# Optimization experiments

Hardware: AMD Instinct MI355X
Metric: run time of the kernel (lower is better)

Reference implementation:

```python
"""Hybrid decoder trunk: DEPTH layers of [adaLN-modulated RMSNorm -> parallel head groups (chunked causal gMLP spatial gating | multi-head latent attention with decoupled rotary key) -> concat -> output projection -> gated residual] followed by [adaLN-modulated RMSNorm -> squared-ReLU MLP -> gated residual], then a final RMSNorm.

Inputs:  x (BATCH, SEQ, D_MODEL) float32, c (BATCH, D_MODEL) float32, positions (BATCH, SEQ) int32, plus per-layer parameters stacked on a leading DEPTH axis.
Output:  (BATCH, SEQ, D_MODEL).
"""
import jax, jax.numpy as jnp
from jax import lax

D_MODEL = 1024
BATCH = 16
SEQ = 2048
DEPTH = 2

D_MIX = D_MODEL
D_GMLP = D_MIX // 2
D_MLA = D_MIX - D_GMLP
GMLP_GROUPS = 8
GMLP_GROUP_DIM = D_GMLP // GMLP_GROUPS
CHUNK = 128
MLA_HEADS = 8
QK_NOPE_DIM = 64
QK_ROPE_DIM = 32
V_HEAD_DIM = D_MLA // MLA_HEADS
Q_RANK = D_MODEL // 4
KV_RANK = D_MODEL // 8
ROPE_THETA = 10000.0
Q_BLOCK = 128
D_FF = 4 * D_MODEL
N_MOD = 6
EPS = 1e-6
D_IN = 2 * D_GMLP + Q_RANK + KV_RANK + QK_ROPE_DIM


def rmsnorm(x, g):
    xf = x.astype(jnp.float32)
    y = xf * lax.rsqrt(jnp.mean(xf * xf, axis=-1, keepdims=True) + EPS)
    return (y * g.astype(jnp.float32)).astype(x.dtype)


def layernorm_noaffine(x):
    xf = x.astype(jnp.float32)
    mu = jnp.mean(xf, axis=-1, keepdims=True)
    d = xf - mu
    y = d * lax.rsqrt(jnp.mean(d * d, axis=-1, keepdims=True) + EPS)
    return y.astype(x.dtype)


def rope_tables(positions, dim):
    freqs = ROPE_THETA ** (-jnp.arange(0, dim, 2, dtype=jnp.float32) / dim)
    ang = positions.astype(jnp.float32)[..., None] * freqs
    return jnp.cos(ang), jnp.sin(ang)


def apply_rope(x, cos, sin):
    half = x.shape[-1] // 2
    x1, x2 = x[..., :half], x[..., half:]
    cos = cos.astype(x.dtype)
    sin = sin.astype(x.dtype)
    return jnp.concatenate([x1 * cos - x2 * sin, x1 * sin + x2 * cos], axis=-1)


def gmlp_mixer(u, v, w_s, b_s):
    """Chunked causal spatial gating: u * (W_s v + b) within each 128-position chunk.
    u, v: (B,S,G,Dg); w_s: (G,CHUNK,CHUNK); b_s: (G,CHUNK)."""
    B, S, G, Dg = u.shape
    n_chunks = S // CHUNK
    u = jax.nn.gelu(u)
    v = layernorm_noaffine(jax.nn.gelu(v))
    causal = jnp.tril(jnp.ones((CHUNK, CHUNK), dtype=bool))
    w = jnp.where(causal[None], w_s, 0.0)
    vc = v.reshape(B, n_chunks, CHUNK, G, Dg)
    mixed = jnp.einsum('gts,bcsgd->bctgd', w, vc) + b_s.T[None, None, :, :, None]
    return u * mixed.reshape(B, S, G, Dg)


def mla_mixer(q_lat, kv_lat, k_rope_raw, cos, sin, g_q, g_kv, w_uq, w_ukv):
    """Multi-head latent attention with decoupled rotary key, causal.
    q_lat (B,S,Q_RANK), kv_lat (B,S,KV_RANK), k_rope_raw (B,S,QK_ROPE_DIM)."""
    B, S, _ = q_lat.shape
    c_q = rmsnorm(q_lat, g_q)
    q = (c_q @ w_uq).reshape(B, S, MLA_HEADS, QK_NOPE_DIM + QK_ROPE_DIM)
    q_nope, q_rope = q[..., :QK_NOPE_DIM], q[..., QK_NOPE_DIM:]
    q_rope = apply_rope(q_rope, cos[:, :, None, :], sin[:, :, None, :])
    c_kv = rmsnorm(kv_lat, g_kv)
    kv = (c_kv @ w_ukv).reshape(B, S, MLA_HEADS, QK_NOPE_DIM + V_HEAD_DIM)
    k_nope, v = kv[..., :QK_NOPE_DIM], kv[..., QK_NOPE_DIM:]
    k_rope = apply_rope(k_rope_raw, cos, sin)
    scale = (QK_NOPE_DIM + QK_ROPE_DIM) ** -0.5
    outs = []
    for i in range(S // Q_BLOCK):
        q0 = i * Q_BLOCK
        kend = q0 + Q_BLOCK
        s = (jnp.einsum('bqhd,bkhd->bhqk', q_nope[:, q0:kend], k_nope[:, :kend])
             + jnp.einsum('bqhr,bkr->bhqk', q_rope[:, q0:kend], k_rope[:, :kend]))
        s = s.astype(jnp.float32) * scale
        qpos = q0 + jnp.arange(Q_BLOCK)
        kpos = jnp.arange(kend)
        s = jnp.where(kpos[None, :] <= qpos[:, None], s, -1e30)
        p = jax.nn.softmax(s, axis=-1).astype(v.dtype)
        outs.append(jnp.einsum('bhqk,bkhd->bqhd', p, v[:, :kend]))
    o = jnp.concatenate(outs, axis=1)
    return o.reshape(B, S, MLA_HEADS * V_HEAD_DIM)


def setup_inputs(seed: int = 0) -> dict:
    key = jax.random.key(seed)
    ks = jax.random.split(key, 24)
    f32 = jnp.float32

    def nrm(k, shape, scale):
        return jax.random.normal(k, shape, f32) * scale

    def gain(k, shape):
        return 1.0 + 0.02 * jax.random.normal(k, shape, f32)

    x = jax.random.normal(ks[0], (BATCH, SEQ, D_MODEL), f32)
    c = jax.random.normal(ks[1], (BATCH, D_MODEL), f32)
    offset = jax.random.randint(ks[2], (BATCH, 1), 0, 1024, dtype=jnp.int32)
    positions = offset + jnp.arange(SEQ, dtype=jnp.int32)[None, :]
    return {
        "x": x,
        "c": c,
        "positions": positions,
        "w_ada": nrm(ks[3], (DEPTH, D_MODEL, N_MOD * D_MODEL), 0.02),
        "b_ada": nrm(ks[4], (DEPTH, N_MOD * D_MODEL), 0.01),
        "norm_mix_g": gain(ks[5], (DEPTH, D_MODEL)),
        "w_in": nrm(ks[6], (DEPTH, D_MODEL, D_IN), D_MODEL ** -0.5),
        "gmlp_ws": nrm(ks[7], (DEPTH, GMLP_GROUPS, CHUNK, CHUNK), CHUNK ** -0.5),
        "gmlp_bs": gain(ks[8], (DEPTH, GMLP_GROUPS, CHUNK)),
        "mla_q_norm_g": gain(ks[9], (DEPTH, Q_RANK)),
        "mla_kv_norm_g": gain(ks[10], (DEPTH, KV_RANK)),
        "mla_w_uq": nrm(ks[11], (DEPTH, Q_RANK, MLA_HEADS * (QK_NOPE_DIM + QK_ROPE_DIM)), Q_RANK ** -0.5),
        "mla_w_ukv": nrm(ks[12], (DEPTH, KV_RANK, MLA_HEADS * (QK_NOPE_DIM + V_HEAD_DIM)), KV_RANK ** -0.5),
        "out_norm_gmlp_g": gain(ks[13], (DEPTH, D_GMLP)),
        "out_norm_mla_g": gain(ks[14], (DEPTH, D_MLA)),
        "w_out": nrm(ks[15], (DEPTH, D_MIX, D_MODEL), D_MIX ** -0.5),
        "norm_ffn_g": gain(ks[16], (DEPTH, D_MODEL)),
        "w_ff1": nrm(ks[17], (DEPTH, D_MODEL, D_FF), D_MODEL ** -0.5),
        "w_ff2": nrm(ks[18], (DEPTH, D_FF, D_MODEL), D_FF ** -0.5),
        "final_norm_g": gain(ks[19], (D_MODEL,)),
    }


def reference(x, c, positions, w_ada, b_ada, norm_mix_g, w_in, gmlp_ws, gmlp_bs,
              mla_q_norm_g, mla_kv_norm_g, mla_w_uq, mla_w_ukv, out_norm_gmlp_g,
              out_norm_mla_g, w_out, norm_ffn_g, w_ff1, w_ff2, final_norm_g):
    B, S, _ = x.shape
    cos, sin = rope_tables(positions, QK_ROPE_DIM)
    c_act = jax.nn.silu(c)
    split_pts = [D_GMLP, 2 * D_GMLP, 2 * D_GMLP + Q_RANK, 2 * D_GMLP + Q_RANK + KV_RANK]
    for l in range(DEPTH):
        mod = c_act @ w_ada[l] + b_ada[l]
        shift1, scale1, gate1, shift2, scale2, gate2 = jnp.split(mod[:, None, :], N_MOD, axis=-1)

        h = rmsnorm(x, norm_mix_g[l]) * (1.0 + scale1) + shift1
        z = h @ w_in[l]
        u, v, q_lat, kv_lat, k_rope_raw = jnp.split(z, split_pts, axis=-1)
        y_g = gmlp_mixer(u.reshape(B, S, GMLP_GROUPS, GMLP_GROUP_DIM),
                         v.reshape(B, S, GMLP_GROUPS, GMLP_GROUP_DIM),
                         gmlp_ws[l], gmlp_bs[l]).reshape(B, S, D_GMLP)
        y_a = mla_mixer(q_lat, kv_lat, k_rope_raw, cos, sin, mla_q_norm_g[l],
                        mla_kv_norm_g[l], mla_w_uq[l], mla_w_ukv[l])
        y = jnp.concatenate([rmsnorm(y_g, out_norm_gmlp_g[l]), rmsnorm(y_a, out_norm_mla_g[l])], axis=-1)
        x = x + gate1 * (y @ w_out[l])

        h = rmsnorm(x, norm_ffn_g[l]) * (1.0 + scale2) + shift2
        f = jnp.square(jax.nn.relu(h @ w_ff1[l])) @ w_ff2[l]
        x = x + gate2 * f
    return rmsnorm(x, final_norm_g)
```

## Files before the change

kernel.hip:

```cpp
#include <hip/hip_runtime.h>
#include <cstdint>
#include <cstdio>
#include <cmath>

typedef unsigned short bf16_t;
typedef short bf16x8 __attribute__((ext_vector_type(8)));
typedef float f32x4 __attribute__((ext_vector_type(4)));

constexpr int DM = 1024, NB = 16, SEQ = 2048, DEPTH = 2, T = NB * SEQ;
constexpr int DG = 512, NGRP = 8, GD = 64, CHUNK = 128, NH = 8, NOPE = 64, ROPE = 32, VD = 64;
constexpr int QR = 256, KVR = 128, DFF = 4096, DIN = 1440, NMOD = 6 * DM;
constexpr int NIN = 1536;
constexpr int NUP = 1792, KUP = 384;
constexpr float EPS = 1e-6f;
constexpr float QSCALE = 0.10206207261596577f * 1.4426950408889634f;

constexpr size_t MiB = 1u << 20;
constexpr size_t WS_CTL = 0;
constexpr size_t WS_MOD = 1 * MiB;
constexpr size_t WS_SHW1 = 2 * MiB;
constexpr size_t WS_GM1 = 2 * MiB + 512 * 1024;
constexpr size_t WS_GM2 = 2 * MiB + 768 * 1024;
constexpr size_t WS_SHW2 = 3 * MiB;
constexpr size_t WS_ROPE = 4 * MiB;
// ... 708 lines not shown
    AT_DMA(0, 0); AT_DMA(1, SLOTB);
    float mhat = 0.f, l_reg = 0.f; f32x16 o[2]; o[0] = f32x16{}; o[1] = f32x16{};
    const int qrel = wid * 32 + r32;
    int sl_cur = 0, sl_nn = 2 * SLOTB;
    AT_LAS const char* kp0 = shm + hi * 1024 + r32 * 16;
    AT_LAS const char* vp0 = shm + VOFF + ((lane >> 4) & 1) * 32 + (lane & 3) * 8 + (4 * hi + ((lane & 15) >> 2)) * 64;
    for (int t = 0; t < NT; ++t) {
        if (t + 1 < NT) { AT_WAIT_BAR(3); } else { AT_WAIT_BAR(0); }
        if (t + 2 < NT) AT_DMA(t + 2, sl_nn);
        const int jb = t - (NT - 4);
        if (jb <= (wid >> 1)) {
            f32x16 p0, p1;
            { AT_LAS const char* kb = kp0 + sl_cur;
#pragma unroll
              for (int d0 = 0; d0 < 6; ++d0) {
                const bf16x8 b0 = *(AT_LAS const bf16x8*)(kb + d0 * 2048), b1 = *(AT_LAS const bf16x8*)(kb + d0 * 2048 + 512);
                if (d0 == 0) { p0 = __builtin_amdgcn_mfma_f32_32x32x16_bf16(b0, qr[0], f32x16{}, 0, 0, 0); p1 = __builtin_amdgcn_mfma_f32_32x32x16_bf16(b1, qr[0], f32x16{}, 0, 0, 0); }
                else { p0 = __builtin_amdgcn_mfma_f32_32x32x16_bf16(b0, qr[d0], p0, 0, 0, 0); p1 = __builtin_amdgcn_mfma_f32_32x32x16_bf16(b1, qr[d0], p1, 0, 0, 0); } } }
            if (jb >= 0) { const int kb = 64 * jb + 4 * hi;
#pragma unroll
                for (int r = 0; r < 16; ++r) { const int kv = kb + (r & 3) + 8 * (r >> 2); if (kv > qrel) p0[r] = -INFINITY; if (kv + 32 > qrel) p1[r] = -INFINITY; } }
            float rm = fmaxf(p0[0], p1[0]);
#pragma unroll
            for (int r = 1; r < 16; ++r) rm = fmaxf(rm, fmaxf(p0[r], p1[r]));
            { auto rr = __builtin_amdgcn_permlane32_swap(__float_as_uint(rm), __float_as_uint(rm), false, false); rm = fmaxf(__uint_as_float(rr[0]), __uint_as_float(rr[1])); }
            const float grow = rm - mhat;
            if (t == 0 || __any(grow > (float)THRL)) {
                const float dl = (t == 0) ? rm : fmaxf(grow, 0.f); const float f = (t == 0) ? 0.f : __builtin_amdgcn_exp2f(-dl);
                mhat = (t == 0) ? rm : mhat + dl; l_reg *= f;
                if (t > 0) { if (hi == 0) wsf[r32] = f; asm volatile("s_waitcnt lgkmcnt(0)" ::: "memory");
#pragma unroll
                    for (int r = 0; r < 16; ++r) { const float fr_ = wsf[crow(r, hi)]; o[0][r] *= fr_; o[1][r] *= fr_; } }
            }
            float sacc = 0.f;
#pragma unroll
            for (int r = 0; r < 16; ++r) { p0[r] = __builtin_amdgcn_exp2f(p0[r] - mhat); p1[r] = __builtin_amdgcn_exp2f(p1[r] - mhat); sacc += p0[r] + p1[r]; }
            l_reg += sacc;
            u32x4 pw0, pw1, pw2, pw3;
#define AT_PK(P, B) pg8::cvt_pk_bf16(P[B], P[B + 1])
            pw0 = (u32x4){AT_PK(p0, 0), AT_PK(p0, 2), AT_PK(p0, 4), AT_PK(p0, 6)}; pw1 = (u32x4){AT_PK(p0, 8), AT_PK(p0, 10), AT_PK(p0, 12), AT_PK(p0, 14)};
            pw2 = (u32x4){AT_PK(p1, 0), AT_PK(p1, 2), AT_PK(p1, 4), AT_PK(p1, 6)}; pw3 = (u32x4){AT_PK(p1, 8), AT_PK(p1, 10), AT_PK(p1, 12), AT_PK(p1, 14)};
#undef AT_PK
            AT_LAS const char* vp = vp0 + sl_cur;
#pragma unroll
            for (int d0 = 0; d0 < 2; ++d0) { s16x4 lo[4], hh[4];
#pragma unroll
                for (int ks = 0; ks < 4; ++ks) { lo[ks] = vtr(vp + d0 * 4096 + ks * 1024); hh[ks] = vtr(vp + d0 * 4096 + ks * 1024 + 512); }
#define AT_VF(k) (bf16x8){lo[k][0], lo[k][1], lo[k][2], lo[k][3], hh[k][0], hh[k][1], hh[k][2], hh[k][3]}
                o[d0] = __builtin_amdgcn_mfma_f32_32x32x16_bf16(__builtin_bit_cast(bf16x8, pw0), AT_VF(0), o[d0], 0, 0, 0);
                o[d0] = __builtin_amdgcn_mfma_f32_32x32x16_bf16(__builtin_bit_cast(bf16x8, pw1), AT_VF(1), o[d0], 0, 0, 0);
                o[d0] = __builtin_amdgcn_mfma_f32_32x32x16_bf16(__builtin_bit_cast(bf16x8, pw2), AT_VF(2), o[d0], 0, 0, 0);
                o[d0] = __builtin_amdgcn_mfma_f32_32x32x16_bf16(__builtin_bit_cast(bf16x8, pw3), AT_VF(3), o[d0], 0, 0, 0);
#undef AT_VF
            }
        }
        sl_cur = (sl_cur == 2 * SLOTB) ? 0 : sl_cur + SLOTB; sl_nn = (sl_nn == 2 * SLOTB) ? 0 : sl_nn + SLOTB;
    }
    { auto rr = __builtin_amdgcn_permlane32_swap(__float_as_uint(l_reg), __float_as_uint(l_reg), false, false); l_reg = __uint_as_float(rr[0]) + __uint_as_float(rr[1]); }
    if (hi == 0) wsf[32 + r32] = __builtin_amdgcn_rcpf(l_reg);
    asm volatile("s_waitcnt lgkmcnt(0)" ::: "memory");
    AT_LAS char* stg = shm + LDS_OST + wid * (32 * OROW);
#pragma unroll
    for (int r = 0; r < 16; ++r) { const int orow = crow(r, hi); const float rl = wsf[32 + orow];
        *(AT_LAS float*)(stg + orow * OROW + r32 * 4) = o[0][r] * rl; *(AT_LAS float*)(stg + orow * OROW + 128 + r32 * 4) = o[1][r] * rl; }
    asm volatile("s_waitcnt lgkmcnt(0)" ::: "memory");
    { const int row = lane >> 1, half = lane & 1; const size_t grow = rowbase + q0 + wid * 32 + row; float ss = 0.f;
      const float* gp = goa + h * 64 + half * 32; bf16_t* yp = Y + grow * DM + 512 + h * 64 + half * 32;
#pragma unroll
      for (int i = 0; i < 4; ++i) { const f32x4 a = *(AT_LAS const f32x4*)(stg + row * OROW + half * 128 + i * 32), c = *(AT_LAS const f32x4*)(stg + row * OROW + half * 128 + i * 32 + 16);
          ss += pg8::hsq4(a) + pg8::hsq4(c);
          *(u32x4*)(yp + i * 8) = pg8::pack8(a * *(const f32x4*)(gp + i * 8), c * *(const f32x4*)(gp + i * 8 + 4)); }
      ss += swz_xor1(ss); if (half == 0) ssqy[grow * 16 + 8 + h] = ss; }
    asm volatile("s_waitcnt lgkmcnt(0)\n\ts_barrier" ::: "memory");
#undef AT_DMA
}
__device__ __forceinline__ void attn_phase(AT_LAS char* lds, int wid0, int vcu, const bf16_t* Q, const bf16_t* KN, const bf16_t* KR, const bf16_t* V, const float* goa, bf16_t* Y, float* ssqy) {
    const int bh = vcu >> 1, s = vcu & 1;
    for (int i = 0; i < 4; ++i) { const int qb = (i == 0) ? s : (i == 1) ? 7 - s : (i == 2) ? 2 + s : 5 - s;
        attn_unit<8>(bh >> 3, bh & 7, qb, Q, KN, KR, V, goa, Y, ssqy, lds, wid0); }
}
}

constexpr int NWAVES = 8;
constexpr int RING_BYTES = 131072;
constexpr int LDSCTL_OFF = 135168, MISC_OFF = LDSCTL_OFF + 320;
constexpr int LDS_BYTES = 147456;
static_assert(att::LDS_BYTES <= LDSCTL_OFF, "attention scratch below the control words");
constexpr int CW_BAR = 4096;
constexpr size_t CTL_ZERO_BYTES = 64 * 1024;

#define GAS __attribute__((address_space(1)))
#define LAS __attribute__((address_space(3)))
typedef GAS unsigned gu32;
#define RLX_AGENT __ATOMIC_RELAXED, __HIP_MEMORY_SCOPE_AGENT
#define XB_TMO      128
#define XB_XCNT(j)  (256  + 64 * (j))
#define XB_XSUB(j)  (1280 + 64 * (j))
#define XB_XGEN(j)  (2304 + 64 * (j))
#define XB_TOP      3328
#define XB_TOPGEN   3392
#define XCD_BAR_WORDS 3456
#define XB_SPIN_CAP (1u << 18)
__device__ __forceinline__ unsigned xb_ld(unsigned* p)              { return __hip_atomic_load(p, __ATOMIC_RELAXED, __HIP_MEMORY_SCOPE_AGENT); }
__device__ __forceinline__ unsigned xb_add(unsigned* p, unsigned v) { return __hip_atomic_fetch_add(p, v, __ATOMIC_RELAXED, __HIP_MEMORY_SCOPE_AGENT); }
__device__ __forceinline__ unsigned xb_xcc_id() { return (unsigned)__builtin_amdgcn_s_getreg((3 << 11) | 20) & 0xFu; }
#define XB_SPIN(cond, bar) do { unsigned _sp = 0; while (cond) { __builtin_amdgcn_s_sleep(1); \
    if ((++_sp & 255u) == 0u) { if (xb_ld(&(bar)[XB_TMO])) break; if (_sp > XB_SPIN_CAP) { atomicAdd(&(bar)[XB_TMO], 1u); break; } } } } while (0)
struct XcdBarrier { unsigned* bar; unsigned x; volatile LAS unsigned* st; };
__device__ __forceinline__ XcdBarrier xcd_barrier_post(unsigned* bar, volatile LAS unsigned* st) {
    XcdBarrier b; b.bar = bar; b.x = xb_xcc_id(); b.st = st;
    if (threadIdx.x == 0) (void)xb_add(&bar[XB_XCNT(b.x)], 1u);
    return b;
}
__device__ __forceinline__ void xcd_barrier_complete(unsigned* bar, unsigned x, unsigned& nloc, unsigned& nx) {
    const unsigned G = gridDim.x * gridDim.y * gridDim.z;
    unsigned sum, cnt, mine, sp = 0u;
    for (;;) {
        sum = 0u; cnt = 0u; mine = 0u;
#pragma unroll
        for (unsigned j = 0; j < 16; ++j) { const unsigned c = xb_ld(&bar[XB_XCNT(j)]); sum += c; cnt += (c > 0u) ? 1u : 0u; mine = (j == x) ? c : mine; }
        if (sum == G) break;
        __builtin_amdgcn_s_sleep(1);
        if ((++sp & 255u) == 0u) { if (xb_ld(&bar[XB_TMO])) break; if (sp > XB_SPIN_CAP) { atomicAdd(&bar[XB_TMO], 1u); break; } }
    }
    nloc = mine > 0u ? mine : 1u; nx = cnt > 0u ? cnt : 1u;
}
__device__ __forceinline__ void xcd_barrier(const XcdBarrier& b, int wid0) {
    asm volatile("s_waitcnt vmcnt(0)" ::: "memory");
    __syncthreads();
    if (wid0 == 0 && lane_id() == 0) {
        unsigned* bar = b.bar;
        __builtin_amdgcn_s_waitcnt(0);
        unsigned nloc = b.st[0], nx = b.st[1];
        if (nloc == 0u) { xcd_barrier_complete(bar, b.x, nloc, nx); b.st[0] = nloc; b.st[1] = nx; }
        const unsigned old = xb_add(&bar[XB_XSUB(b.x)], 1u);
        const unsigned gen = old / nloc;
        if (old + 1u == (gen + 1u) * nloc) {
            __builtin_amdgcn_fence(__ATOMIC_RELEASE, "agent");
            asm volatile("s_waitcnt vmcnt(0)" ::: "memory");
            const unsigned og = xb_add(&bar[XB_TOP], 1u);
            const unsigned tg = og / nx;
            if (og + 1u == (tg + 1u) * nx) xb_add(&bar[XB_TOPGEN], 1u);
            else XB_SPIN(xb_ld(&bar[XB_TOPGEN]) == tg, bar);
            __builtin_amdgcn_fence(__ATOMIC_ACQUIRE, "agent");
            xb_add(&bar[XB_XGEN(b.x)], 1u);
            asm volatile("s_waitcnt vmcnt(0)" ::: "memory");
        } else {
            XB_SPIN(xb_ld(&bar[XB_XGEN(b.x)]) == gen, bar);
            __builtin_amdgcn_fence(__ATOMIC_ACQUIRE, "agent");
            asm volatile("s_waitcnt vmcnt(0)" ::: "memory");
        }
    }
    __syncthreads();
}

#ifndef DBG_ONLY
#define DBG_K(i) (k == (i))
#else
#define DBG_K(i) (k == (i) && (i) == DBG_ONLY)
#endif
constexpr int PH_P0A = 0, PH_P0B = 1, PH_L0 = 2, PH_PER_LAYER = 7, PH_FINAL = PH_L0 + DEPTH * PH_PER_LAYER, PH_END = PH_FINAL + 1;
struct Args { const void* in[20]; float* out; unsigned char* ws; int ph_lo, ph_hi; };

__global__ void __launch_bounds__(NWAVES * 64, 2) mk_fwd(Args args) {
    extern __shared__ __attribute__((aligned(16))) unsigned char lds[];
    LAS unsigned char* L = (LAS unsigned char*)lds;
    volatile LAS unsigned* MISC = (volatile LAS unsigned*)(L + MISC_OFF);
    const int tid = threadIdx.x; const int wid0 = __builtin_amdgcn_readfirstlane(tid >> 6);
    const int G = gridDim.x, bx = blockIdx.x, vcu = (G % 8 == 0) ? (bx % 8) * (G / 8) + bx / 8 : bx;
    unsigned char* ws0 = args.ws;
    for (int u = tid; u < (LDS_BYTES - LDSCTL_OFF) / 4; u += NWAVES * 64) ((LAS unsigned*)(L + LDSCTL_OFF))[u] = 0u;
    __syncthreads();
    XcdBarrier bar; bar.bar = (unsigned*)(ws0 + WS_CTL) + CW_BAR; bar.x = 0; bar.st = nullptr;
    if (args.ph_hi - args.ph_lo > 1) bar = xcd_barrier_post((unsigned*)(ws0 + WS_CTL) + CW_BAR, MISC + 8);

    for (int ph = args.ph_lo; ph < args.ph_hi; ++ph) {
        int zi = 0; asm volatile("" : "+s"(zi));
        unsigned char* ws = args.ws + zi; float* out = args.out + zi;
#define INP(i) ((const float*)args.in[(i) + zi])
        const float* x = INP(0);
        float* MOD = (float*)(ws + WS_MOD); float* SHW1 = (float*)(ws + WS_SHW1); float* SHW2 = (float*)(ws + WS_SHW2); float* RT = (float*)(ws + WS_ROPE);
        float* GM1 = (float*)(ws + WS_GM1); float* GM2 = (float*)(ws + WS_GM2);
        float* SSQ1 = (float*)(ws + WS_SSQ1); float* SSQ2 = (float*)(ws + WS_SSQ2); float* SSQY = (float*)(ws + WS_SSQY); float* SSQQ = (float*)(ws + WS_SSQQ);
        bf16_t* GW = (bf16_t*)(ws + WS_GW); bf16_t* A = (bf16_t*)(ws + WS_A); bf16_t* U = (bf16_t*)(ws + WS_U); bf16_t* VN = (bf16_t*)(ws + WS_VN);
        bf16_t* CQKV = (bf16_t*)(ws + WS_CQKV); bf16_t* KR = (bf16_t*)(ws + WS_KR); bf16_t* Q = (bf16_t*)(ws + WS_Q); bf16_t* KN = (bf16_t*)(ws + WS_KN); bf16_t* V = (bf16_t*)(ws + WS_V);
        bf16_t* Y = (bf16_t*)(ws + WS_Y); bf16_t* H = (bf16_t*)(ws + WS_H);
        if (ph >= PH_L0 && ph < PH_FINAL) {
            const int l = (ph - PH_L0) / PH_PER_LAYER, k = (ph - PH_L0) % PH_PER_LAYER;
            const bf16_t* Wl = (const bf16_t*)(ws + WS_W + (size_t)l * WL_STRIDE);
            const float* modl = MOD + (size_t)l * NB * NMOD;
            if (DBG_K(0)) {
                pg8::Gemm g{A, (const bf16_t*)((const unsigned char*)Wl + WL_IN), T, NIN, DM}; pg8::StaticOrder S; S.init(T, NIN, G, bx);
                pg8::EpiIn E{SSQ1, SHW1 + (size_t)l * NB * NIN, INP(9) + l * QR, INP(10) + l * KVR, RT, U, VN, CQKV, KR, SSQQ};
                pg8::gemm_phase<pg8::EpiIn, pg8::StaticOrder, true, true>(L, g, S, E, wid0);
            } else if (DBG_K(1)) {
                pg8::Gemm g{CQKV, (const bf16_t*)((const unsigned char*)Wl + WL_UP), T, NUP, KUP}; pg8::StaticOrder S; S.init(T, NUP, G, bx);
                pg8::EpiUp E{SSQQ, RT, Q, KN, V};
                pg8::gemm_phase<pg8::EpiUp, pg8::StaticOrder, true, true>(L, g, S, E, wid0);
            } else if (DBG_K(2)) {
                gm::gmlp_phase(L, wid0, vcu, U, VN, GW + (size_t)l * NGRP * CHUNK * CHUNK, INP(8) + l * NGRP * CHUNK, INP(13) + l * DG, Y, SSQY);
            } else if (DBG_K(3)) {
                att::attn_phase((LAS char*)L, wid0, vcu, Q, KN, KR, V, INP(14) + l * DG, Y, SSQY);
            } else if (DBG_K(4)) {
                pg8::Gemm g{Y, (const bf16_t*)((const unsigned char*)Wl + WL_OUT), T, DM, DM}; pg8::StaticOrder S; S.init(T, DM, G, bx);
                pg8::EpiRes<true> E{SSQY, l == 0 ? x : out, out, modl + 2 * DM, GM2 + (size_t)l * NB * DM, A, SSQ2};
                pg8::gemm_phase<pg8::EpiRes<true>, pg8::StaticOrder, true, true>(L, g, S, E, wid0);
            } else if (DBG_K(5)) {
                pg8::Gemm g{A, (const bf16_t*)((const unsigned char*)Wl + WL_1), T, DFF, DM}; pg8::StaticOrder S; S.init(T, DFF, G, bx);
                pg8::EpiFf1 E{SSQ2, SHW2 + (size_t)l * NB * DFF, H};
                pg8::gemm_phase<pg8::EpiFf1, pg8::StaticOrder, true, true>(L, g, S, E, wid0);
            } else if (DBG_K(6)) {
                pg8::Gemm g{H, (const bf16_t*)((const unsigned char*)Wl + WL_2), T, DM, DFF}; pg8::StaticOrder S; S.init(T, DM, G, bx);
                pg8::EpiRes<false> E{nullptr, out, out, modl + 5 * DM, (l + 1 < DEPTH) ? GM1 + (size_t)(l + 1) * NB * DM : nullptr, A, SSQ1};
                pg8::gemm_phase<pg8::EpiRes<false>, pg8::StaticOrder, true, true>(L, g, S, E, wid0);
            }
        }
        if (ph + 1 < args.ph_hi) { const int k = (ph >= PH_L0 && ph < PH_FINAL) ? (ph - PH_L0) % PH_PER_LAYER : -1; if (k != 1) xcd_barrier(bar, wid0); }
    }
}

#ifndef MK_IN
#define MK_IN 1
#endif
#ifndef MK_UP
#define MK_UP 1
#endif
#ifndef MK_GMLP
#define MK_GMLP 1
#endif
#ifndef MK_ATTN
#define MK_ATTN 1
#endif
#ifndef MK_OUT
#define MK_OUT 1
#endif
#ifndef MK_FF1
#define MK_FF1 1
#endif
#ifndef MK_FF2
#define MK_FF2 1
#endif
template <class Epi> static void gemm_naive(hipStream_t st, const bf16_t* A, int lda, const bf16_t* Bt, int ldb, int M, int N, int K, const Epi& e) {
    hipLaunchKernelGGL((k_gemm_naive<Epi>), dim3(N / 64, M / 64), dim3(256), 0, st, A, lda, Bt, ldb, K, e);
}
static int g_grid = 0;
static void launch_mk(hipStream_t st, Args a, int lo, int hi) {
    a.ph_lo = lo; a.ph_hi = hi;
    hipLaunchKernelGGL(mk_fwd, dim3(g_grid), dim3(NWAVES * 64), LDS_BYTES, st, a);
}
extern "C" void kernel_launch(void* const* d_in, const int* in_sizes, int n_in, void* d_out, int out_size, void* d_ws, size_t ws_size, hipStream_t stream) {
    if (n_in != 20 || out_size != T * DM || ws_size < WS_END) { fprintf(stderr, "kernel_launch: unexpected sizes n_in %d out %d ws %zu\n", n_in, out_size, ws_size); return; }
    if (g_grid == 0) {
        int dev = 0, cus = 0; hipGetDevice(&dev); hipDeviceGetAttribute(&cus, hipDeviceAttributeMultiprocessorCount, dev);
        if (hipFuncSetAttribute((const void*)mk_fwd, hipFuncAttributeMaxDynamicSharedMemorySize, LDS_BYTES) != hipSuccess) fprintf(stderr, "kernel_launch: hipFuncSetAttribute failed\n");
        g_grid = cus > 0 ? cus : 256;
    }
    const float* x = (const float*)d_in[0]; const float* c = (const float*)d_in[1]; const int* pos = (const int*)d_in[2];
    const float* w_ada = (const float*)d_in[3]; const float* b_ada = (const float*)d_in[4]; const float* g_mix = (const float*)d_in[5];
    const float* w_in = (const float*)d_in[6]; const float* g_ws = (const float*)d_in[7]; const float* g_bs = (const float*)d_in[8];
    const float* g_q = (const float*)d_in[9]; const float* g_kv = (const float*)d_in[10]; const float* w_uq = (const float*)d_in[11]; const float* w_ukv = (const float*)d_in[12];
    const float* g_og = (const float*)d_in[13]; const float* g_oa = (const float*)d_in[14]; const float* w_out = (const float*)d_in[15];
    const float* g_ffn = (const float*)d_in[16]; const float* w_ff1 = (const float*)d_in[17]; const float* w_ff2 = (const float*)d_in[18]; const float* g_fin = (const float*)d_in[19];
    unsigned char* ws = (unsigned char*)d_ws; float* out = (float*)d_out;
    float* MOD = (float*)(ws + WS_MOD); float* SHW1 = (float*)(ws + WS_SHW1); float* SHW2 = (float*)(ws + WS_SHW2); float* RT = (float*)(ws + WS_ROPE);
    float* GM1 = (float*)(ws + WS_GM1); float* GM2 = (float*)(ws + WS_GM2);
    float* SSQ1 = (float*)(ws + WS_SSQ1); float* SSQ2 = (float*)(ws + WS_SSQ2); float* SSQY = (float*)(ws + WS_SSQY); float* SSQQ = (float*)(ws + WS_SSQQ);
    bf16_t* GW = (bf16_t*)(ws + WS_GW); bf16_t* A = (bf16_t*)(ws + WS_A); bf16_t* U = (bf16_t*)(ws + WS_U); bf16_t* VN = (bf16_t*)(ws + WS_VN);
    bf16_t* CQKV = (bf16_t*)(ws + WS_CQKV); bf16_t* KR = (bf16_t*)(ws + WS_KR); bf16_t* Q = (bf16_t*)(ws + WS_Q); bf16_t* KN = (bf16_t*)(ws + WS_KN); bf16_t* V = (bf16_t*)(ws + WS_V);
    bf16_t* Y = (bf16_t*)(ws + WS_Y); bf16_t* H = (bf16_t*)(ws + WS_H); float* GV = (float*)(ws + WS_GV); float* ZL = (float*)(ws + WS_ZL); float* QRT = (float*)(ws + WS_QRT);
    auto WL = [&](int l, size_t off) { return (bf16_t*)(ws + WS_W + (size_t)l * WL_STRIDE + off); };
    Args a{}; for (int i = 0; i < 20; ++i) a.in[i] = d_in[i]; a.out = out; a.ws = ws;
    hipMemsetAsync(ws + WS_CTL, 0, CTL_ZERO_BYTES, stream);

    hipLaunchKernelGGL(k_rope_table, dim3(T * 16 / 256), dim3(256), 0, stream, pos, RT);
    hipLaunchKernelGGL(k_prep_gw, dim3(DEPTH * NGRP * CHUNK * CHUNK / 256), dim3(256), 0, stream, g_ws, GW);
    for (int l = 0; l < DEPTH; ++l) {
        hipLaunchKernelGGL(k_prep_w, dim3((NIN * DM + 255) / 256), dim3(256), 0, stream, w_in + (size_t)l * DM * DIN, DM, DIN, WL(l, WL_IN), NIN, 1);
        hipLaunchKernelGGL(k_prep_wup, dim3((NUP * KUP + 255) / 256), dim3(256), 0, stream, w_uq + (size_t)l * QR * 768, w_ukv + (size_t)l * KVR * 1024, WL(l, WL_UP));
        hipLaunchKernelGGL(k_prep_w, dim3(DM * DM / 256), dim3(256), 0, stream, w_out + (size_t)l * DM * DM, DM, DM, WL(l, WL_OUT), DM, 0);
        hipLaunchKernelGGL(k_prep_w, dim3(DFF * DM / 256), dim3(256), 0, stream, w_ff1 + (size_t)l * DM * DFF, DM, DFF, WL(l, WL_1), DFF, 0);
        hipLaunchKernelGGL(k_prep_w, dim3(DFF * DM / 256), dim3(256), 0, stream, w_ff2 + (size_t)l * DFF * DM, DFF, DM, WL(l, WL_2), DM, 0);
        hipLaunchKernelGGL(k_smallm, dim3(NMOD / 64), dim3(512), 0, stream, c, DM, 1, w_ada + (size_t)l * DM * NMOD, NMOD, NMOD, 0, b_ada + (size_t)l * NMOD, MOD + (size_t)l * NB * NMOD, NMOD, NMOD);
    }
    for (int l = 0; l < DEPTH; ++l) {
        hipLaunchKernelGGL(k_smallm, dim3(NIN / 64), dim3(512), 0, stream, MOD + (size_t)l * NB * NMOD + 0, NMOD, 0, w_in + (size_t)l * DM * DIN, DIN, DIN, 1, (const float*)nullptr, SHW1 + (size_t)l * NB * NIN, NIN, NIN);
        hipLaunchKernelGGL(k_smallm, dim3(DFF / 64), dim3(512), 0, stream, MOD + (size_t)l * NB * NMOD + 3 * DM, NMOD, 0, w_ff1 + (size_t)l * DM * DFF, DFF, DFF, 0, (const float*)nullptr, SHW2 + (size_t)l * NB * DFF, DFF, DFF);
    }
    hipLaunchKernelGGL(k_gm, dim3(DEPTH * NB * DM / 256), dim3(256), 0, stream, g_mix, MOD, 1, GM1);
    hipLaunchKernelGGL(k_gm, dim3(DEPTH * NB * DM / 256), dim3(256), 0, stream, g_ffn, MOD, 4, GM2);
    hipLaunchKernelGGL(k_modx, dim3(T / 4), dim3(256), 0, stream, x, g_mix, MOD + 1 * DM, NMOD, A, SSQ1);

    for (int l = 0; l < DEPTH; ++l) {
        const float* modl = MOD + (size_t)l * NB * NMOD; const int P = PH_L0 + l * PH_PER_LAYER;
#if MK_IN
        launch_mk(stream, a, P + 0, P + 1);
#else
        { EpiInNaive e{0, SSQ1, SHW1 + (size_t)l * NB * NIN, U, GV, ZL}; gemm_naive(stream, A, DM, WL(l, WL_IN), DM, T, NIN, DM, e); }
        hipLaunchKernelGGL(k_vn, dim3(T * NGRP / 4), dim3(256), 0, stream, GV, VN);
        hipLaunchKernelGGL(k_lat, dim3(T / 4), dim3(256), 0, stream, ZL, g_q + l * QR, g_kv + l * KVR, RT, CQKV, SSQQ, KR);
#endif
#if MK_UP
        launch_mk(stream, a, P + 1, P + 2);
#else
        { EpiUpNaive e{0, SSQQ, Q, QRT, KN, V}; gemm_naive(stream, CQKV, KUP, WL(l, WL_UP), KUP, T, NUP, KUP, e); }
        hipLaunchKernelGGL(k_rope_q, dim3(T * NH * 16 / 256), dim3(256), 0, stream, QRT, RT, Q);
#endif
#if MK_GMLP
        launch_mk(stream, a, P + 2, P + 3);
#else
        hipLaunchKernelGGL(k_gmlp_naive, dim3(T), dim3(512), 0, stream, U, VN, GW + (size_t)l * NGRP * CHUNK * CHUNK, g_bs + l * NGRP * CHUNK, g_og + l * DG, Y, SSQY);
#endif
#if MK_ATTN
        launch_mk(stream, a, P + 3, P + 4);
#else
        hipLaunchKernelGGL(k_attn_naive, dim3(T / 64, NH), dim3(64), 0, stream, Q, KN, KR, V, g_oa + l * DG, Y, SSQY);
#endif
#if MK_OUT
        launch_mk(stream, a, P + 4, P + 5);
#else
        { EpiOutNaive e{512, SSQY, l == 0 ? x : out, out, modl + 2 * DM}; gemm_naive(stream, Y, DM, WL(l, WL_OUT), DM, T, DM, DM, e); }
        hipLaunchKernelGGL(k_modx, dim3(T / 4), dim3(256), 0, stream, out, g_ffn + l * DM, modl + 4 * DM, NMOD, A, SSQ2);
#endif
#if MK_FF1
        launch_mk(stream, a, P + 5, P + 6);
#else
        { EpiFf1Naive e{0, SSQ2, SHW2 + (size_t)l * NB * DFF, H}; gemm_naive(stream, A, DM, WL(l, WL_1), DM, T, DFF, DM, e); }
#endif
#if MK_FF2
        launch_mk(stream, a, P + 6, P + 7);
#else
        { EpiFf2Naive e{0, out, modl + 5 * DM}; gemm_naive(stream, H, DFF, WL(l, WL_2), DFF, T, DM, DFF, e); }
        if (l + 1 < DEPTH) hipLaunchKernelGGL(k_modx, dim3(T / 4), dim3(256), 0, stream, out, g_mix + (l + 1) * DM, MOD + (size_t)(l + 1) * NB * NMOD + 1 * DM, NMOD, A, SSQ1);
#endif
    }
    hipLaunchKernelGGL(k_final, dim3(T / 4), dim3(256), 0, stream, out, g_fin, out);
}
```

Before: 2.655 ms.

## Fold prologue and final norm into persistent megakernel with single launch

Moves the prologue work (weight transposes/bf16 conversion, adaLN modulation GEMVs, rope table, gMLP weight masking, initial modulated norm) and the final RMSNorm into device phases of the persistent megakernel. The whole forward then runs as one launch, with grid-wide XCD barriers between phases. The phase dispatch loop is unrolled into templated per-layer code so phase selection is resolved statically. This removes many small kernel launches and inter-kernel gaps. In exchange, the prologue work now runs inside the persistent grid with extra barrier syncs, and the weight prep work is distributed less efficiently than in dedicated kernels.

```diff
diff --git a/kernel.hip b/kernel.hip
--- a/kernel.hip
+++ b/kernel.hip
@@ -814,6 +814,118 @@
 }
 
 constexpr int NWAVES = 8;
+struct Args { const void* in[20]; float* out; unsigned char* ws; int ph_lo, ph_hi; };
+namespace pro {
+#define PR_LAS __attribute__((address_space(3)))
+__device__ __forceinline__ unsigned pk2(float lo, float hi) { return (unsigned)f2bf(lo) | ((unsigned)f2bf(hi) << 16); }
+template <int MODE  >
+__device__ __forceinline__ void tr_item(const float* W, int ldw, bf16_t* WT, int out_ld, int out_koff, int nblk, PR_LAS float* scr, int item, int lane) {
+    const int kb = item / nblk, nb = item - kb * nblk, k0 = 64 * kb, n0 = 32 * nb;
+    const int pn = n0 + (lane & 31); const int sc = MODE == 0 ? pn : (MODE == 1 ? win_src(pn) : wup_qcol(pn));
+#pragma unroll 8
+    for (int i = 0; i < 32; ++i) { const int kk = 2 * i + (lane >> 5); scr[kk * 33 + (lane & 31)] = (sc >= 0) ? W[(size_t)(k0 + kk) * ldw + sc] : 0.f; }
+    asm volatile("s_waitcnt lgkmcnt(0)" ::: "memory");
+    const int c = lane & 7;
+#pragma unroll
+    for (int j = 0; j < 4; ++j) { const int n = (lane >> 3) + 8 * j; const PR_LAS float* s = scr + (8 * c) * 33 + n;
+        pg8::u32x4 o; o.x = pk2(s[0 * 33], s[1 * 33]); o.y = pk2(s[2 * 33], s[3 * 33]); o.z = pk2(s[4 * 33], s[5 * 33]); o.w = pk2(s[6 * 33], s[7 * 33]);
+        *(pg8::u32x4*)(WT + (size_t)(n0 + n) * out_ld + out_koff + k0 + 8 * c) = o; }
+    asm volatile("s_waitcnt lgkmcnt(0)" ::: "memory");
+}
+__device__ __forceinline__ void smallm_unit(PR_LAS unsigned char* lds, int tid, const float* in, int in_stride, bool act, const float* W, int ldw, int N, bool winmap, const float* bias, float* out, int out_stride, int p0) {
+    PR_LAS float* sin_ = (PR_LAS float*)lds; PR_LAS float* red = (PR_LAS float*)(lds + 65536);
+    const int lane = tid & 63, wave = tid >> 6;
+    for (int e = tid; e < 16 * 1024; e += 512) { const int b = e >> 10, k = e & 1023; float v = in[(size_t)b * in_stride + k]; if (act) v = v / (1.f + __expf(-v)); sin_[k * 16 + b] = v; }
+    __syncthreads();
+    const int p = p0 + lane; const int s = winmap ? win_src(p) : p; const bool ok = (s >= 0 && s < N);
+    float acc[16];
+#pragma unroll
+    for (int b = 0; b < 16; ++b) acc[b] = 0.f;
+#pragma unroll 4
+    for (int k = wave * 128; k < wave * 128 + 128; ++k) {
+        const float w = ok ? W[(size_t)k * ldw + s] : 0.f;
+        const PR_LAS f32x4* sp = (const PR_LAS f32x4*)(sin_ + k * 16);
+#pragma unroll
+        for (int q = 0; q < 4; ++q) { const f32x4 v = sp[q]; acc[4 * q] += v[0] * w; acc[4 * q + 1] += v[1] * w; acc[4 * q + 2] += v[2] * w; acc[4 * q + 3] += v[3] * w; }
+    }
+#pragma unroll
+    for (int b = 0; b < 16; ++b) red[(wave * 64 + lane) * 16 + b] = acc[b];
+    __syncthreads();
+    for (int e = tid; e < 64 * 16; e += 512) { const int l = e >> 4, b = e & 15; float sum = 0.f;
+#pragma unroll
+        for (int w = 0; w < 8; ++w) sum += red[(w * 64 + l) * 16 + b];
+        out[(size_t)b * out_stride + p0 + l] = sum + (bias ? bias[p0 + l] : 0.f); }
+    __syncthreads();
+}
+__device__ __forceinline__ float wsum(float v) {
+    v += __int_as_float(__builtin_amdgcn_ds_swizzle(__float_as_int(v), 0x041F)); v += __int_as_float(__builtin_amdgcn_ds_swizzle(__float_as_int(v), 0x081F));
+    v += __int_as_float(__builtin_amdgcn_ds_swizzle(__float_as_int(v), 0x101F)); v += __int_as_float(__builtin_amdgcn_ds_swizzle(__float_as_int(v), 0x201F));
+    v += __int_as_float(__builtin_amdgcn_ds_swizzle(__float_as_int(v), 0x401F));
+    auto rr = __builtin_amdgcn_permlane32_swap(__float_as_uint(v), __float_as_uint(v), false, false); return __uint_as_float(rr[0]) + __uint_as_float(rr[1]);
+}
+__device__ __forceinline__ void phase0a(PR_LAS unsigned char* lds, int wid0, int vcu, int G, const Args& args, int zi, unsigned char* ws) {
+    int tid_ = wid0 * 64 + lane_id(); asm volatile("" : "+v"(tid_));
+    const int tid = tid_, lane = tid & 63, wave = tid >> 6;
+#define PIN(i) ((const float*)args.in[(i) + zi])
+    for (int un = vcu; un < DEPTH * (NMOD / 64); un += G) { const int l = un / (NMOD / 64), p0 = (un % (NMOD / 64)) * 64;
+        smallm_unit(lds, tid, PIN(1), DM, true, PIN(3) + (size_t)l * DM * NMOD, NMOD, NMOD, false, PIN(4) + (size_t)l * NMOD, (float*)(ws + WS_MOD) + (size_t)l * NB * NMOD, NMOD, p0); }
+    { const int* pos = (const int*)args.in[2 + zi]; float* rope = (float*)(ws + WS_ROPE);
+      for (int idx = vcu * 512 + tid; idx < T * 16; idx += G * 512) { const int t = idx >> 4, i = idx & 15;
+          const float freq = exp2f(-(float)i * (13.287712379549449f / 16.0f)); const float ang = (float)pos[t] * freq;
+          rope[t * 32 + i] = cosf(ang); rope[t * 32 + 16 + i] = sinf(ang); } }
+    { const float* gws = PIN(7); bf16_t* gw = (bf16_t*)(ws + WS_GW);
+      for (int idx = vcu * 512 + tid; idx < DEPTH * NGRP * CHUNK * CHUNK; idx += G * 512) { const int s = idx & 127, t = (idx >> 7) & 127; gw[idx] = (s <= t) ? f2bf(gws[idx]) : (bf16_t)0; } }
+    PR_LAS float* scr = (PR_LAS float*)(lds + wave * 16384);
+    const int gw_ = vcu * NWAVES + wave, NGW = G * NWAVES;
+    constexpr int I_IN = (DM / 64) * (NIN / 32), I_UQ = (QR / 64) * (768 / 32), I_UKV = (KVR / 64) * (1024 / 32), I_OUT = (DM / 64) * (DM / 32), I_1 = (DM / 64) * (DFF / 32), I_2 = (DFF / 64) * (DM / 32);
+    constexpr int I_LAYER = I_IN + I_UQ + I_UKV + I_OUT + I_1 + I_2;
+    for (int it = gw_; it < DEPTH * I_LAYER; it += NGW) {
+        const int l = it / I_LAYER; int r = it - l * I_LAYER; unsigned char* wl = ws + WS_W + (size_t)l * WL_STRIDE;
+        if (r < I_IN) { tr_item<1>(PIN(6) + (size_t)l * DM * DIN, DIN, (bf16_t*)(wl + WL_IN), DM, 0, NIN / 32, scr, r, lane); continue; } r -= I_IN;
+        if (r < I_UQ) { tr_item<2>(PIN(11) + (size_t)l * QR * 768, 768, (bf16_t*)(wl + WL_UP), KUP, 0, 768 / 32, scr, r, lane); continue; } r -= I_UQ;
+        if (r < I_UKV) { tr_item<0>(PIN(12) + (size_t)l * KVR * 1024, 1024, (bf16_t*)(wl + WL_UP) + (size_t)768 * KUP, KUP, 256, 1024 / 32, scr, r, lane); continue; } r -= I_UKV;
+        if (r < I_OUT) { tr_item<0>(PIN(15) + (size_t)l * DM * DM, DM, (bf16_t*)(wl + WL_OUT), DM, 0, DM / 32, scr, r, lane); continue; } r -= I_OUT;
+        if (r < I_1) { tr_item<0>(PIN(17) + (size_t)l * DM * DFF, DFF, (bf16_t*)(wl + WL_1), DM, 0, DFF / 32, scr, r, lane); continue; } r -= I_1;
+        tr_item<0>(PIN(18) + (size_t)l * DFF * DM, DM, (bf16_t*)(wl + WL_2), DFF, 0, DM / 32, scr, r, lane);
+    }
+    for (int idx = vcu * 512 + tid; idx < DEPTH * (768 * 16 + 1024 * 32); idx += G * 512) {
+        const int l = idx / (768 * 16 + 1024 * 32); int r = idx - l * (768 * 16 + 1024 * 32); bf16_t* wup = (bf16_t*)(ws + WS_W + (size_t)l * WL_STRIDE + WL_UP);
+        pg8::u32x4 z; z.x = 0u; z.y = 0u; z.z = 0u; z.w = 0u;
+        if (r < 768 * 16) { const int row = r >> 4, c = r & 15; *(pg8::u32x4*)(wup + (size_t)row * KUP + 256 + 8 * c) = z; }
+        else { r -= 768 * 16; const int row = 768 + (r >> 5), c = r & 31; *(pg8::u32x4*)(wup + (size_t)row * KUP + 8 * c) = z; } }
+#undef PIN
+}
+__device__ __forceinline__ void phase0b(PR_LAS unsigned char* lds, int wid0, int vcu, int G, const Args& args, int zi, unsigned char* ws) {
+    int tid_ = wid0 * 64 + lane_id(); asm volatile("" : "+v"(tid_));
+    const int tid = tid_, lane = tid & 63, wave = tid >> 6;
+#define PIN(i) ((const float*)args.in[(i) + zi])
+    float* MOD = (float*)(ws + WS_MOD);
+    constexpr int U1 = NIN / 64, U2 = DFF / 64;
+    for (int un = vcu; un < DEPTH * (U1 + U2); un += G) { const int l = un / (U1 + U2), r = un % (U1 + U2); const float* modl = MOD + (size_t)l * NB * NMOD;
+        if (r < U1) smallm_unit(lds, tid, modl, NMOD, false, PIN(6) + (size_t)l * DM * DIN, DIN, DIN, true, nullptr, (float*)(ws + WS_SHW1) + (size_t)l * NB * NIN, NIN, r * 64);
+        else smallm_unit(lds, tid, modl + 3 * DM, NMOD, false, PIN(17) + (size_t)l * DM * DFF, DFF, DFF, false, nullptr, (float*)(ws + WS_SHW2) + (size_t)l * NB * DFF, DFF, (r - U1) * 64); }
+    for (int idx = vcu * 512 + tid; idx < DEPTH * NB * DM; idx += G * 512) { const int c = idx & 1023, b = (idx >> 10) & 15, l = idx >> 14; const float* m = MOD + ((size_t)l * NB + b) * NMOD;
+        ((float*)(ws + WS_GM1))[idx] = PIN(5)[l * DM + c] * (1.f + m[1 * DM + c]); ((float*)(ws + WS_GM2))[idx] = PIN(16)[l * DM + c] * (1.f + m[4 * DM + c]); }
+    { const float* x = PIN(0); const float* g = PIN(5); bf16_t* A = (bf16_t*)(ws + WS_A); float* ssq = (float*)(ws + WS_SSQ1);
+      for (int row = vcu * NWAVES + wave; row < T; row += G * NWAVES) { const int b = row / SEQ; const f32x4* xr = (const f32x4*)(x + (size_t)row * DM); const float* sc = MOD + (size_t)b * NMOD + DM; float s = 0.f;
+#pragma unroll
+          for (int j = 0; j < 4; ++j) { const f32x4 v = xr[lane + 64 * j]; s += pg8::hsq4(v); const int c = 4 * (lane + 64 * j); const f32x4 gv = *(const f32x4*)(g + c), sv = *(const f32x4*)(sc + c);
+              *(pg8::u32x2*)(A + (size_t)row * DM + c) = pg8::pack4(v * gv * (sv + 1.f)); }
+          s = wsum(s); if (lane < 16) ssq[(size_t)row * 16 + lane] = (lane == 0) ? s : 0.f; } }
+#undef PIN
+}
+__device__ __forceinline__ void phase_final(int wid0, int vcu, int G, const float* g, float* out) {
+    int tid_ = wid0 * 64 + lane_id(); asm volatile("" : "+v"(tid_));
+    const int lane = tid_ & 63, wave = tid_ >> 6;
+    for (int row = vcu * NWAVES + wave; row < T; row += G * NWAVES) { f32x4* xr = (f32x4*)(out + (size_t)row * DM); f32x4 v[4]; float s = 0.f;
+#pragma unroll
+        for (int j = 0; j < 4; ++j) { v[j] = xr[lane + 64 * j]; s += pg8::hsq4(v[j]); }
+        const float rstd = rsqrtf(wsum(s) * (1.f / DM) + EPS);
+#pragma unroll
+        for (int j = 0; j < 4; ++j) { const f32x4 gv = *(const f32x4*)(g + 4 * (lane + 64 * j)); xr[lane + 64 * j] = v[j] * rstd * gv; } }
+}
+}
+
 constexpr int RING_BYTES = 131072;
 constexpr int LDSCTL_OFF = 135168, MISC_OFF = LDSCTL_OFF + 320;
 constexpr int LDS_BYTES = 147456;
@@ -839,9 +951,9 @@
 #define XB_SPIN(cond, bar) do { unsigned _sp = 0; while (cond) { __builtin_amdgcn_s_sleep(1); \
     if ((++_sp & 255u) == 0u) { if (xb_ld(&(bar)[XB_TMO])) break; if (_sp > XB_SPIN_CAP) { atomicAdd(&(bar)[XB_TMO], 1u); break; } } } } while (0)
 struct XcdBarrier { unsigned* bar; unsigned x; volatile LAS unsigned* st; };
-__device__ __forceinline__ XcdBarrier xcd_barrier_post(unsigned* bar, volatile LAS unsigned* st) {
+__device__ __forceinline__ XcdBarrier xcd_barrier_post(unsigned* bar, volatile LAS unsigned* st, int wid0) {
     XcdBarrier b; b.bar = bar; b.x = xb_xcc_id(); b.st = st;
-    if (threadIdx.x == 0) (void)xb_add(&bar[XB_XCNT(b.x)], 1u);
+    if (wid0 == 0 && lane_id() == 0) (void)xb_add(&bar[XB_XCNT(b.x)], 1u);
     return b;
 }
 __device__ __forceinline__ void xcd_barrier_complete(unsigned* bar, unsigned x, unsigned& nloc, unsigned& nx) {
@@ -861,7 +973,8 @@
     asm volatile("s_waitcnt vmcnt(0)" ::: "memory");
     __syncthreads();
     if (wid0 == 0 && lane_id() == 0) {
-        unsigned* bar = b.bar;
+        unsigned zo = 0; asm volatile("" : "+s"(zo));
+        unsigned* bar = b.bar + zo;
         __builtin_amdgcn_s_waitcnt(0);
         unsigned nloc = b.st[0], nx = b.st[1];
         if (nloc == 0u) { xcd_barrier_complete(bar, b.x, nloc, nx); b.st[0] = nloc; b.st[1] = nx; }
@@ -886,71 +999,72 @@
     __syncthreads();
 }
 
-#ifndef DBG_ONLY
-#define DBG_K(i) (k == (i))
-#else
-#define DBG_K(i) (k == (i) && (i) == DBG_ONLY)
-#endif
 constexpr int PH_P0A = 0, PH_P0B = 1, PH_L0 = 2, PH_PER_LAYER = 7, PH_FINAL = PH_L0 + DEPTH * PH_PER_LAYER, PH_END = PH_FINAL + 1;
-struct Args { const void* in[20]; float* out; unsigned char* ws; int ph_lo, ph_hi; };
-
+
+#define MK_IN_(k) (lo <= (k) && (k) < hi)
+#define MK_SEAM(k) do { if (MK_IN_(k) && MK_IN_((k) + 1)) xcd_barrier(bar, wid0); } while (0)
+#define MK_PTRS() int zi = 0; asm volatile("" : "+s"(zi)); unsigned char* ws = args.ws + zi; float* out = args.out + zi; (void)out; (void)ws
+#define INP(i) ((const float*)args.in[(i) + zi])
+template <int l>
+__device__ __forceinline__ void layer_phases(const Args& args, LAS unsigned char* L, const XcdBarrier& bar, int wid0, int vcu, int G, int bx, int lo, int hi) {
+    constexpr int P = PH_L0 + l * PH_PER_LAYER;
+    if (MK_IN_(P + 0)) { MK_PTRS();
+        pg8::Gemm g{(bf16_t*)(ws + WS_A), (const bf16_t*)(ws + WS_W + (size_t)l * WL_STRIDE + WL_IN), T, NIN, DM}; pg8::StaticOrder S; S.init(T, NIN, G, bx);
+        pg8::EpiIn E{(float*)(ws + WS_SSQ1), (float*)(ws + WS_SHW1) + (size_t)l * NB * NIN, INP(9) + l * QR, INP(10) + l * KVR, (float*)(ws + WS_ROPE), (bf16_t*)(ws + WS_U), (bf16_t*)(ws + WS_VN), (bf16_t*)(ws + WS_CQKV), (bf16_t*)(ws + WS_KR), (float*)(ws + WS_SSQQ)};
+        pg8::gemm_phase<pg8::EpiIn, pg8::StaticOrder, true, true>(L, g, S, E, wid0); }
+    MK_SEAM(P + 0);
+    if (MK_IN_(P + 1)) { MK_PTRS();
+        pg8::Gemm g{(bf16_t*)(ws + WS_CQKV), (const bf16_t*)(ws + WS_W + (size_t)l * WL_STRIDE + WL_UP), T, NUP, KUP}; pg8::StaticOrder S; S.init(T, NUP, G, bx);
+        pg8::EpiUp E{(float*)(ws + WS_SSQQ), (float*)(ws + WS_ROPE), (bf16_t*)(ws + WS_Q), (bf16_t*)(ws + WS_KN), (bf16_t*)(ws + WS_V)};
+        pg8::gemm_phase<pg8::EpiUp, pg8::StaticOrder, true, true>(L, g, S, E, wid0); }
+    if (MK_IN_(P + 2)) { MK_PTRS();
+        gm::gmlp_phase(L, wid0, vcu, (bf16_t*)(ws + WS_U), (bf16_t*)(ws + WS_VN), (bf16_t*)(ws + WS_GW) + (size_t)l * NGRP * CHUNK * CHUNK, INP(8) + l * NGRP * CHUNK, INP(13) + l * DG, (bf16_t*)(ws + WS_Y), (float*)(ws + WS_SSQY)); }
+    MK_SEAM(P + 2);
+    if (MK_IN_(P + 3)) { MK_PTRS();
+        att::attn_phase((LAS char*)L, wid0, vcu, (bf16_t*)(ws + WS_Q), (bf16_t*)(ws + WS_KN), (bf16_t*)(ws + WS_KR), (bf16_t*)(ws + WS_V), INP(14) + l * DG, (bf16_t*)(ws + WS_Y), (float*)(ws + WS_SSQY)); }
+    MK_SEAM(P + 3);
+    if (MK_IN_(P + 4)) { MK_PTRS();
+        pg8::Gemm g{(bf16_t*)(ws + WS_Y), (const bf16_t*)(ws + WS_W + (size_t)l * WL_STRIDE + WL_OUT), T, DM, DM}; pg8::StaticOrder S; S.init(T, DM, G, bx);
+        pg8::EpiRes<true> E{(float*)(ws + WS_SSQY), l == 0 ? INP(0) : (const float*)out, out, (float*)(ws + WS_MOD) + (size_t)l * NB * NMOD + 2 * DM, (float*)(ws + WS_GM2) + (size_t)l * NB * DM, (bf16_t*)(ws + WS_A), (float*)(ws + WS_SSQ2)};
+        pg8::gemm_phase<pg8::EpiRes<true>, pg8::StaticOrder, true, true>(L, g, S, E, wid0); }
+    MK_SEAM(P + 4);
+    if (MK_IN_(P + 5)) { MK_PTRS();
+        pg8::Gemm g{(bf16_t*)(ws + WS_A), (const bf16_t*)(ws + WS_W + (size_t)l * WL_STRIDE + WL_1), T, DFF, DM}; pg8::StaticOrder S; S.init(T, DFF, G, bx);
+        pg8::EpiFf1 E{(float*)(ws + WS_SSQ2), (float*)(ws + WS_SHW2) + (size_t)l * NB * DFF, (bf16_t*)(ws + WS_H)};
+        pg8::gemm_phase<pg8::EpiFf1, pg8::StaticOrder, true, true>(L, g, S, E, wid0); }
+    MK_SEAM(P + 5);
+    if (MK_IN_(P + 6)) { MK_PTRS();
+        pg8::Gemm g{(bf16_t*)(ws + WS_H), (const bf16_t*)(ws + WS_W + (size_t)l * WL_STRIDE + WL_2), T, DM, DFF}; pg8::StaticOrder S; S.init(T, DM, G, bx);
+        pg8::EpiRes<false> E{nullptr, out, out, (float*)(ws + WS_MOD) + (size_t)l * NB * NMOD + 5 * DM, (l + 1 < DEPTH) ? (float*)(ws + WS_GM1) + (size_t)(l + 1) * NB * DM : nullptr, (bf16_t*)(ws + WS_A), (float*)(ws + WS_SSQ1)};
+        pg8::gemm_phase<pg8::EpiRes<false>, pg8::StaticOrder, true, true>(L, g, S, E, wid0); }
+    MK_SEAM(P + 6);
+}
 __global__ void __launch_bounds__(NWAVES * 64, 2) mk_fwd(Args args) {
     extern __shared__ __attribute__((aligned(16))) unsigned char lds[];
     LAS unsigned char* L = (LAS unsigned char*)lds;
     volatile LAS unsigned* MISC = (volatile LAS unsigned*)(L + MISC_OFF);
-    const int tid = threadIdx.x; const int wid0 = __builtin_amdgcn_readfirstlane(tid >> 6);
+    const int wid0 = __builtin_amdgcn_readfirstlane((int)threadIdx.x >> 6);
     const int G = gridDim.x, bx = blockIdx.x, vcu = (G % 8 == 0) ? (bx % 8) * (G / 8) + bx / 8 : bx;
-    unsigned char* ws0 = args.ws;
-    for (int u = tid; u < (LDS_BYTES - LDSCTL_OFF) / 4; u += NWAVES * 64) ((LAS unsigned*)(L + LDSCTL_OFF))[u] = 0u;
+    { const int t0 = wid0 * 64 + lane_id(); for (int u = t0; u < (LDS_BYTES - LDSCTL_OFF) / 4; u += NWAVES * 64) ((LAS unsigned*)(L + LDSCTL_OFF))[u] = 0u; }
     __syncthreads();
-    XcdBarrier bar; bar.bar = (unsigned*)(ws0 + WS_CTL) + CW_BAR; bar.x = 0; bar.st = nullptr;
-    if (args.ph_hi - args.ph_lo > 1) bar = xcd_barrier_post((unsigned*)(ws0 + WS_CTL) + CW_BAR, MISC + 8);
-
-    for (int ph = args.ph_lo; ph < args.ph_hi; ++ph) {
-        int zi = 0; asm volatile("" : "+s"(zi));
-        unsigned char* ws = args.ws + zi; float* out = args.out + zi;
-#define INP(i) ((const float*)args.in[(i) + zi])
-        const float* x = INP(0);
-        float* MOD = (float*)(ws + WS_MOD); float* SHW1 = (float*)(ws + WS_SHW1); float* SHW2 = (float*)(ws + WS_SHW2); float* RT = (float*)(ws + WS_ROPE);
-        float* GM1 = (float*)(ws + WS_GM1); float* GM2 = (float*)(ws + WS_GM2);
-        float* SSQ1 = (float*)(ws + WS_SSQ1); float* SSQ2 = (float*)(ws + WS_SSQ2); float* SSQY = (float*)(ws + WS_SSQY); float* SSQQ = (float*)(ws + WS_SSQQ);
-        bf16_t* GW = (bf16_t*)(ws + WS_GW); bf16_t* A = (bf16_t*)(ws + WS_A); bf16_t* U = (bf16_t*)(ws + WS_U); bf16_t* VN = (bf16_t*)(ws + WS_VN);
-        bf16_t* CQKV = (bf16_t*)(ws + WS_CQKV); bf16_t* KR = (bf16_t*)(ws + WS_KR); bf16_t* Q = (bf16_t*)(ws + WS_Q); bf16_t* KN = (bf16_t*)(ws + WS_KN); bf16_t* V = (bf16_t*)(ws + WS_V);
-        bf16_t* Y = (bf16_t*)(ws + WS_Y); bf16_t* H = (bf16_t*)(ws + WS_H);
-        if (ph >= PH_L0 && ph < PH_FINAL) {
-            const int l = (ph - PH_L0) / PH_PER_LAYER, k = (ph - PH_L0) % PH_PER_LAYER;
-            const bf16_t* Wl = (const bf16_t*)(ws + WS_W + (size_t)l * WL_STRIDE);
-            const float* modl = MOD + (size_t)l * NB * NMOD;
-            if (DBG_K(0)) {
-                pg8::Gemm g{A, (const bf16_t*)((const unsigned char*)Wl + WL_IN), T, NIN, DM}; pg8::StaticOrder S; S.init(T, NIN, G, bx);
-                pg8::EpiIn E{SSQ1, SHW1 + (size_t)l * NB * NIN, INP(9) + l * QR, INP(10) + l * KVR, RT, U, VN, CQKV, KR, SSQQ};
-                pg8::gemm_phase<pg8::EpiIn, pg8::StaticOrder, true, true>(L, g, S, E, wid0);
-            } else if (DBG_K(1)) {
-                pg8::Gemm g{CQKV, (const bf16_t*)((const unsigned char*)Wl + WL_UP), T, NUP, KUP}; pg8::StaticOrder S; S.init(T, NUP, G, bx);
-                pg8::EpiUp E{SSQQ, RT, Q, KN, V};
-                pg8::gemm_phase<pg8::EpiUp, pg8::StaticOrder, true, true>(L, g, S, E, wid0);
-            } else if (DBG_K(2)) {
-                gm::gmlp_phase(L, wid0, vcu, U, VN, GW + (size_t)l * NGRP * CHUNK * CHUNK, INP(8) + l * NGRP * CHUNK, INP(13) + l * DG, Y, SSQY);
-            } else if (DBG_K(3)) {
-                att::attn_phase((LAS char*)L, wid0, vcu, Q, KN, KR, V, INP(14) + l * DG, Y, SSQY);
-            } else if (DBG_K(4)) {
-                pg8::Gemm g{Y, (const bf16_t*)((const unsigned char*)Wl + WL_OUT), T, DM, DM}; pg8::StaticOrder S; S.init(T, DM, G, bx);
-                pg8::EpiRes<true> E{SSQY, l == 0 ? x : out, out, modl + 2 * DM, GM2 + (size_t)l * NB * DM, A, SSQ2};
-                pg8::gemm_phase<pg8::EpiRes<true>, pg8::StaticOrder, true, true>(L, g, S, E, wid0);
-            } else if (DBG_K(5)) {
-                pg8::Gemm g{A, (const bf16_t*)((const unsigned char*)Wl + WL_1), T, DFF, DM}; pg8::StaticOrder S; S.init(T, DFF, G, bx);
-                pg8::EpiFf1 E{SSQ2, SHW2 + (size_t)l * NB * DFF, H};
-                pg8::gemm_phase<pg8::EpiFf1, pg8::StaticOrder, true, true>(L, g, S, E, wid0);
-            } else if (DBG_K(6)) {
-                pg8::Gemm g{H, (const bf16_t*)((const unsigned char*)Wl + WL_2), T, DM, DFF}; pg8::StaticOrder S; S.init(T, DM, G, bx);
-                pg8::EpiRes<false> E{nullptr, out, out, modl + 5 * DM, (l + 1 < DEPTH) ? GM1 + (size_t)(l + 1) * NB * DM : nullptr, A, SSQ1};
-                pg8::gemm_phase<pg8::EpiRes<false>, pg8::StaticOrder, true, true>(L, g, S, E, wid0);
-            }
-        }
-        if (ph + 1 < args.ph_hi) { const int k = (ph >= PH_L0 && ph < PH_FINAL) ? (ph - PH_L0) % PH_PER_LAYER : -1; if (k != 1) xcd_barrier(bar, wid0); }
-    }
-}
-
+    const int lo = __builtin_amdgcn_readfirstlane(args.ph_lo), hi = __builtin_amdgcn_readfirstlane(args.ph_hi);
+    XcdBarrier bar; bar.bar = (unsigned*)(args.ws + WS_CTL) + CW_BAR; bar.x = 0; bar.st = nullptr;
+    if (hi - lo > 1) bar = xcd_barrier_post((unsigned*)(args.ws + WS_CTL) + CW_BAR, MISC + 8, wid0);
+    if (MK_IN_(PH_P0A)) { MK_PTRS(); pro::phase0a(L, wid0, vcu, G, args, zi, ws); }
+    MK_SEAM(PH_P0A);
+    if (MK_IN_(PH_P0B)) { MK_PTRS(); pro::phase0b(L, wid0, vcu, G, args, zi, ws); }
+    MK_SEAM(PH_P0B);
+    layer_phases<0>(args, L, bar, wid0, vcu, G, bx, lo, hi);
+    layer_phases<1>(args, L, bar, wid0, vcu, G, bx, lo, hi);
+    if (MK_IN_(PH_FINAL)) { MK_PTRS(); pro::phase_final(wid0, vcu, G, INP(19), out); }
+}
+
+#ifndef ONE_LAUNCH
+#define ONE_LAUNCH 1
+#endif
+#ifndef MK_PRO
+#define MK_PRO 1
+#endif
 #ifndef MK_IN
 #define MK_IN 1
 #endif
@@ -1004,6 +1118,14 @@
     Args a{}; for (int i = 0; i < 20; ++i) a.in[i] = d_in[i]; a.out = out; a.ws = ws;
     hipMemsetAsync(ws + WS_CTL, 0, CTL_ZERO_BYTES, stream);
 
+#if ONE_LAUNCH
+    launch_mk(stream, a, 0, PH_END);
+    return;
+#endif
+#if MK_PRO
+    launch_mk(stream, a, PH_P0A, PH_P0A + 1);
+    launch_mk(stream, a, PH_P0B, PH_P0B + 1);
+#else
     hipLaunchKernelGGL(k_rope_table, dim3(T * 16 / 256), dim3(256), 0, stream, pos, RT);
     hipLaunchKernelGGL(k_prep_gw, dim3(DEPTH * NGRP * CHUNK * CHUNK / 256), dim3(256), 0, stream, g_ws, GW);
     for (int l = 0; l < DEPTH; ++l) {
@@ -1022,6 +1144,7 @@
     hipLaunchKernelGGL(k_gm, dim3(DEPTH * NB * DM / 256), dim3(256), 0, stream, g_ffn, MOD, 4, GM2);
     hipLaunchKernelGGL(k_modx, dim3(T / 4), dim3(256), 0, stream, x, g_mix, MOD + 1 * DM, NMOD, A, SSQ1);
 
+#endif
     for (int l = 0; l < DEPTH; ++l) {
         const float* modl = MOD + (size_t)l * NB * NMOD; const int P = PH_L0 + l * PH_PER_LAYER;
 #if MK_IN
@@ -1065,5 +1188,9 @@
         if (l + 1 < DEPTH) hipLaunchKernelGGL(k_modx, dim3(T / 4), dim3(256), 0, stream, out, g_mix + (l + 1) * DM, MOD + (size_t)(l + 1) * NB * NMOD + 1 * DM, NMOD, A, SSQ1);
 #endif
     }
+#if MK_PRO
+    launch_mk(stream, a, PH_FINAL, PH_FINAL + 1);
+#else
     hipLaunchKernelGGL(k_final, dim3(T / 4), dim3(256), 0, stream, out, g_fin, out);
-}
+#endif
+}
```

Result: faster. 2.354 ms (-11.3%).
